# Kernel tuning notes

Measured on AMD Instinct MI355X. Metric: run time of the kernel, lower is better.

Reference implementation:

```python
import math
import jax, jax.numpy as jnp
from jax import lax
import numpy as np

D_MODEL = 1024
BATCH = 8
SEQ = 4096
DEPTH = 4
DEC_BATCH = 2
DEC_SEQ = 16384

N_META = 16
GRID_W = 64
EPS = 1e-6
NEG = -1e30
S5_WIDTH = 256
S5_GROUP = 16
S5_GROUPS = S5_WIDTH // S5_GROUP
S5_STATE = 64
NA_HEADS = 8
NA_HEAD_DIM = 64
NA_WIDTH = NA_HEADS * NA_HEAD_DIM
NA_ROWS = 8
NA_COLS = 16
NA_QBLOCK = 16
NA_KBLOCK = NA_QBLOCK + NA_COLS
HG_HEADS = 4
HG_DK = 64
HG_DV = 64
HG_WIDTH = HG_HEADS * HG_DK
HG_CHUNK = 64
FFN_HIDDEN = -(-8 * D_MODEL // (3 * 256)) * 256
IN_SIZES = [S5_WIDTH, NA_WIDTH, NA_WIDTH, NA_WIDTH, HG_WIDTH, HG_WIDTH, HG_WIDTH, HG_WIDTH, HG_WIDTH, D_MODEL, D_MODEL, D_MODEL]
IN_WIDTH = sum(IN_SIZES)


def rms_norm(x, g):
    xf = x.astype(jnp.float32)
    y = xf * lax.rsqrt(jnp.mean(xf * xf, axis=-1, keepdims=True) + EPS)
    return (y * g.astype(jnp.float32)).astype(x.dtype)


def s5_scan_dir(u, a_re, a_im, log_dt, b_re, b_im, c_re, c_im, reverse):
    dt = jnp.exp(log_dt)[:, None]
    mag = jnp.exp(a_re * dt)
    lbar_re = mag * jnp.cos(a_im * dt)
    lbar_im = mag * jnp.sin(a_im * dt)
    den = a_re * a_re + a_im * a_im
    nr = lbar_re - 1.0
    ni = lbar_im
    z_re = (nr * a_re + ni * a_im) / den
    z_im = (ni * a_re - nr * a_im) / den
    bbar_re = z_re[..., None] * b_re - z_im[..., None] * b_im
    bbar_im = z_re[..., None] * b_im + z_im[..., None] * b_re
    bu_re = jnp.einsum('blgc,gpc->blgp', u, bbar_re)
    bu_im = jnp.einsum('blgc,gpc->blgp', u, bbar_im)
    lr = jnp.broadcast_to(lbar_re, bu_re.shape)
    li = jnp.broadcast_to(lbar_im, bu_re.shape)

    def combine(e1, e2):
        a1r, a1i, b1r, b1i = e1
        a2r, a2i, b2r, b2i = e2
        return (a1r * a2r - a1i * a2i, a1r * a2i + a1i * a2r,
                a2r * b1r - a2i * b1i + b2r, a2r * b1i + a2i * b1r + b2i)

    _, _, xr, xi = lax.associative_scan(combine, (lr, li, bu_re, bu_im), axis=1, reverse=reverse)
    return jnp.einsum('blgp,gcp->blgc', xr, c_re) - jnp.einsum('blgp,gcp->blgc', xi, c_im)


def s5_mixer(u, a_re, a_im, log_dt, b_re, b_im, c_re, c_im, d_skip, w_glu):
    f32 = jnp.float32
    bsz, L, _ = u.shape
    uf = u.astype(f32)
    ug = uf.reshape(bsz, L, S5_GROUPS, S5_GROUP)
    y = (s5_scan_dir(ug, a_re[0].astype(f32), a_im[0].astype(f32), log_dt[0].astype(f32), b_re[0].astype(f32),
                     b_im[0].astype(f32), c_re[0].astype(f32), c_im[0].astype(f32), False)
         + s5_scan_dir(ug, a_re[1].astype(f32), a_im[1].astype(f32), log_dt[1].astype(f32), b_re[1].astype(f32),
                       b_im[1].astype(f32), c_re[1].astype(f32), c_im[1].astype(f32), True))
    y = y.reshape(bsz, L, S5_WIDTH) + d_skip.astype(f32) * uf
    y = jax.nn.gelu(y)
    y = y * jax.nn.sigmoid(y @ w_glu.astype(f32))
    return y.astype(u.dtype)


def neighborhood_attention(q, k, v, rpb):
    bsz, L, _ = q.shape
    n_tok = L - N_META
    rows = n_tok // GRID_W
    kr = min(NA_ROWS, rows)
    scale = NA_HEAD_DIM ** -0.5
    q = q.reshape(bsz, L, NA_HEADS, NA_HEAD_DIM) * scale
    k = k.reshape(bsz, L, NA_HEADS, NA_HEAD_DIM)
    v = v.reshape(bsz, L, NA_HEADS, NA_HEAD_DIM)
    qm, km, vm = q[:, :N_META], k[:, :N_META], v[:, :N_META]
    sm = jnp.einsum('bqhd,bkhd->bhqk', qm, km).astype(jnp.float32)
    om = jnp.einsum('bhqk,bkhd->bqhd', jax.nn.softmax(sm, axis=-1).astype(v.dtype), vm)
    grid = lambda t: t[:, N_META:].reshape(bsz, rows, GRID_W, NA_HEADS, NA_HEAD_DIM)
    qg, kg, vg = grid(q), grid(k), grid(v)
    ncb = GRID_W // NA_QBLOCK
    qcols = np.arange(GRID_W).reshape(ncb, NA_QBLOCK)
    ks = np.clip(np.arange(ncb) * NA_QBLOCK - NA_COLS // 2, 0, GRID_W - NA_KBLOCK)
    kcols = ks[:, None] + np.arange(NA_KBLOCK)
    wstart = np.clip(qcols - NA_COLS // 2, 0, GRID_W - NA_COLS)
    colmask = (kcols[:, None, :] >= wstart[..., None]) & (kcols[:, None, :] < wstart[..., None] + NA_COLS)
    dcol = np.clip(kcols[:, None, :] - qcols[..., None], -(NA_COLS - 1), NA_COLS - 1) + NA_COLS - 1
    mask = np.broadcast_to(colmask[:, :, None, :], (ncb, NA_QBLOCK, kr, NA_KBLOCK)).reshape(ncb, NA_QBLOCK, kr * NA_KBLOCK)
    rpb = rpb.astype(jnp.float32)

    def row_fn(args):
        r, q_row = args
        rs = jnp.clip(r - NA_ROWS // 2, 0, rows - kr)
        k_strip = lax.dynamic_slice_in_dim(kg, rs, kr, axis=1)
        v_strip = lax.dynamic_slice_in_dim(vg, rs, kr, axis=1)
        k_blk = k_strip[:, :, kcols].transpose(0, 2, 1, 3, 4, 5).reshape(bsz, ncb, kr * NA_KBLOCK, NA_HEADS, NA_HEAD_DIM)
        v_blk = v_strip[:, :, kcols].transpose(0, 2, 1, 3, 4, 5).reshape(bsz, ncb, kr * NA_KBLOCK, NA_HEADS, NA_HEAD_DIM)
        q_blk = q_row.reshape(bsz, ncb, NA_QBLOCK, NA_HEADS, NA_HEAD_DIM)
        drow = rs + jnp.arange(kr) - r + NA_ROWS - 1
        bias = rpb[:, drow][:, :, dcol]
        bias = bias.transpose(0, 2, 3, 1, 4).reshape(NA_HEADS, ncb, NA_QBLOCK, kr * NA_KBLOCK)
        s_loc = jnp.einsum('bnqhd,bnkhd->bhnqk', q_blk, k_blk).astype(jnp.float32) + bias
        s_loc = jnp.where(mask, s_loc, NEG)
        s_meta = jnp.einsum('bnqhd,bmhd->bhnqm', q_blk, km).astype(jnp.float32)
        p = jax.nn.softmax(jnp.concatenate([s_meta, s_loc], axis=-1), axis=-1).astype(v.dtype)
        o = (jnp.einsum('bhnqm,bmhd->bnqhd', p[..., :N_META], vm)
             + jnp.einsum('bhnqk,bnkhd->bnqhd', p[..., N_META:], v_blk))
        return o.reshape(bsz, GRID_W, NA_HEADS, NA_HEAD_DIM)

    og = lax.map(row_fn, (jnp.arange(rows), qg.transpose(1, 0, 2, 3, 4)))
    og = og.transpose(1, 0, 2, 3, 4).reshape(bsz, n_tok, NA_WIDTH)
    return jnp.concatenate([om.reshape(bsz, N_META, NA_WIDTH), og], axis=1)


def chunk_recurrence(q, k, v, g):
    bsz, Lp, nh, dk = q.shape
    dv = v.shape[-1]
    nc = Lp // HG_CHUNK
    to_chunks = lambda t: t.reshape(bsz, nc, HG_CHUNK, nh, t.shape[-1]).transpose(1, 0, 3, 2, 4)
    tri = np.tril(np.ones((HG_CHUNK, HG_CHUNK), dtype=bool))[:, :, None]

    def step(S, xs):
        qc, kc, vc, gc = xs
        b = jnp.cumsum(gc, axis=2)
        o_inter = jnp.einsum('bhcd,bhde->bhce', qc * jnp.exp(b), S)
        diff = b[:, :, :, None, :] - b[:, :, None, :, :]
        decay = jnp.where(tri, jnp.exp(jnp.where(tri, diff, 0.0)), 0.0)
        att = jnp.einsum('bhid,bhjd,bhijd->bhij', qc, kc, decay)
        o_intra = jnp.einsum('bhij,bhje->bhie', att, vc)
        b_last = b[:, :, -1:, :]
        S = jnp.exp(b_last[:, :, 0, :, None]) * S + jnp.einsum('bhjd,bhje->bhde', kc * jnp.exp(b_last - b), vc)
        return S, o_inter + o_intra

    S0 = jnp.zeros((bsz, nh, dk, dv), jnp.float32)
    _, o = lax.scan(step, S0, (to_chunks(q), to_chunks(k), to_chunks(v), to_chunks(g)))
    return o.transpose(1, 0, 3, 2, 4).reshape(bsz, Lp, nh, dv)


def hgrn2_mixer(q, f_fwd, f_bwd, i, g_out, lb, onorm_g):
    f32 = jnp.float32
    bsz, L, _ = q.shape
    pad = HG_CHUNK - N_META
    heads = lambda t: jnp.pad(t.astype(f32), ((0, 0), (pad, 0), (0, 0))).reshape(bsz, L + pad, HG_HEADS, -1)
    qh = heads(jax.nn.silu(q.astype(f32)))
    vh = heads(i)
    lb = lb.astype(f32)

    def gates(f):
        ff = f.astype(f32)
        fg = lb + (1.0 - lb) * jax.nn.sigmoid(ff)
        log_f = jnp.log(fg)
        kk = (1.0 - lb) * jax.nn.sigmoid(-ff)
        return heads(kk), heads(log_f)

    kf, gf = gates(f_fwd)
    kb, gb = gates(f_bwd)
    flip = lambda t: jnp.flip(t, axis=1)
    o = chunk_recurrence(qh, kf, vh, gf) + flip(chunk_recurrence(flip(qh), flip(kb), flip(vh), flip(gb)))
    o = o[:, pad:]
    o = o * lax.rsqrt(jnp.mean(o * o, axis=-1, keepdims=True) + EPS) * onorm_g.astype(f32)
    o = o.reshape(bsz, L, HG_WIDTH) * jax.nn.silu(g_out.astype(f32))
    return o.astype(q.dtype)


def hybrid_layer(h, lb, norm1_g, w_in, s5_a_re, s5_a_im, s5_log_dt, s5_b_re, s5_b_im, s5_c_re, s5_c_im,
                 s5_d, s5_w_glu, na_rpb, hg_onorm_g, w_up_a, w_up_b, w_up_c, w_o, norm2_g,
                 w_ffn_gate, w_ffn_up, w_ffn_down):
    xn = rms_norm(h, norm1_g)
    z = xn @ w_in
    (u_a, q_b, k_b, v_b, q_c, f_cf, f_cb, i_c, g_c, gt_a, gt_b, gt_c) = jnp.split(
        z, list(np.cumsum(IN_SIZES)[:-1]), axis=-1)
    y_a = s5_mixer(u_a, s5_a_re, s5_a_im, s5_log_dt, s5_b_re, s5_b_im, s5_c_re, s5_c_im, s5_d, s5_w_glu) @ w_up_a
    y_b = neighborhood_attention(q_b, k_b, v_b, na_rpb) @ w_up_b
    y_c = hgrn2_mixer(q_c, f_cf, f_cb, i_c, g_c, lb, hg_onorm_g) @ w_up_c
    mix = jax.nn.sigmoid(gt_a) * y_a + jax.nn.sigmoid(gt_b) * y_b + jax.nn.sigmoid(gt_c) * y_c
    h = h + mix @ w_o
    hn = rms_norm(h, norm2_g)
    h = h + (jax.nn.silu(hn @ w_ffn_gate) * (hn @ w_ffn_up)) @ w_ffn_down
    return h


def trunk(x, lbs, meta_tokens, norm1_g, w_in, s5_a_re, s5_a_im, s5_log_dt, s5_b_re, s5_b_im, s5_c_re, s5_c_im,
          s5_d, s5_w_glu, na_rpb, hg_onorm_g, w_up_a, w_up_b, w_up_c, w_o, norm2_g,
          w_ffn_gate, w_ffn_up, w_ffn_down, final_norm_g):
    bsz = x.shape[0]
    meta = jnp.broadcast_to(meta_tokens[None].astype(x.dtype), (bsz, N_META, D_MODEL))
    h = jnp.concatenate([meta, x], axis=1)
    for l in range(DEPTH):
        h = hybrid_layer(h, lbs[l], norm1_g[l], w_in[l], s5_a_re[l], s5_a_im[l], s5_log_dt[l], s5_b_re[l],
                         s5_b_im[l], s5_c_re[l], s5_c_im[l], s5_d[l], s5_w_glu[l], na_rpb[l], hg_onorm_g[l],
                         w_up_a[l], w_up_b[l], w_up_c[l], w_o[l], norm2_g[l],
                         w_ffn_gate[l], w_ffn_up[l], w_ffn_down[l])
    h = rms_norm(h, final_norm_g)
# ... rest of the reference not shown
```

## Files before the change

### kernel.hip

```cpp
#include <hip/hip_runtime.h>
#include <hip/hip_cooperative_groups.h>
#include <cstdio>
#include <cstdint>
namespace cg = cooperative_groups;

#define LAS __attribute__((address_space(3)))
typedef unsigned short bf16_t;
typedef short bf16x8 __attribute__((ext_vector_type(8)));
typedef float f32x4 __attribute__((ext_vector_type(4)));
typedef unsigned u32x4 __attribute__((ext_vector_type(4)));
typedef unsigned u32x2 __attribute__((ext_vector_type(2)));

#define WAVE_SYNC() asm volatile("s_waitcnt lgkmcnt(0)" ::: "memory")
__device__ __forceinline__ int opaque_tid() { int t = threadIdx.x; asm volatile("" : "+v"(t)); return t; }

__device__ __forceinline__ unsigned f2bf(float f) { unsigned u = __builtin_bit_cast(unsigned, f); return (u + 0x7fffu + ((u >> 16) & 1u)) >> 16; }
__device__ __forceinline__ unsigned pk2(float lo, float hi) { return f2bf(lo) | (f2bf(hi) << 16); }
__device__ __forceinline__ float bf2f(bf16_t b) { return __builtin_bit_cast(float, (unsigned)b << 16); }
__device__ __forceinline__ float bflo(unsigned w) { return __builtin_bit_cast(float, w << 16); }
__device__ __forceinline__ float bfhi(unsigned w) { return __builtin_bit_cast(float, w & 0xffff0000u); }
__device__ __forceinline__ float sigm(float x) { return 1.f / (1.f + __expf(-x)); }
__device__ __forceinline__ float gelu_tanh(float y) { const float a = 0.7978845608028654f * (y + 0.044715f * y * y * y); const float th = 1.f - 2.f / (__expf(2.f * a) + 1.f); return 0.5f * y * (1.f + th); }
__device__ __forceinline__ u32x4 pack8(f32x4 a, f32x4 b) { u32x4 w; w.x = pk2(a[0], a[1]); w.y = pk2(a[2], a[3]); w.z = pk2(b[0], b[1]); w.w = pk2(b[2], b[3]); return w; }
__device__ __forceinline__ float wave_sum(float v) {
// ... 477 lines not shown
                        for (int r = 0; r < 4; ++r) {
                            const int t = stt * 32 + mt * 16 + fq * 4 + r;
                            const float y = gelu_tanh(yacc[stt][mt][r] + dsk * uv[(stt * 2 + mt) * 4 + r]);
                            zc[(size_t)t * ZW + 512 + g * 16 + fr] = (bf16_t)f2bf(y);
                        }
                    }
                }
        }
    }
}

__device__ __forceinline__ void s5_passB(const Ctx& X, const Grp& gp, int gtid, int GT) {
    const int n = gp.nseq * 2048;
    for (int e = gtid; e < n; e += GT) {
        const int sl = e >> 11, r = e & 2047, dir = r >> 10;
        const float l16r = X.l16[r * 2], l16i = X.l16[r * 2 + 1], l64r = X.l64[r * 2], l64i = X.l64[r * 2 + 1];
        float sr = 0.f, si = 0.f;
        for (int k0 = 0; k0 < gp.nch; k0 += 8) {
            float er[8], ei[8];
#pragma unroll
            for (int j = 0; j < 8; ++j) { const int k = k0 + j; if (k < gp.nch) { const int c = dir ? gp.nch - 1 - k : k; const float* pp = X.s5s + ((size_t)(sl * gp.nch + c) * 2048 + r) * 2; er[j] = pp[0]; ei[j] = pp[1]; } else { er[j] = 0.f; ei[j] = 0.f; } }
#pragma unroll
            for (int j = 0; j < 8; ++j) { const int k = k0 + j; if (k < gp.nch) { const int c = dir ? gp.nch - 1 - k : k; float* pp = X.s5s + ((size_t)(sl * gp.nch + c) * 2048 + r) * 2; pp[0] = sr; pp[1] = si;
                    const float pr = c == 0 ? l16r : l64r, pi = c == 0 ? l16i : l64i;
                    const float nr = pr * sr - pi * si + er[j], ni = pr * si + pi * sr + ei[j]; sr = nr; si = ni; } }
        }
    }
}

typedef short v4i16_t __attribute__((ext_vector_type(4)));
__device__ __forceinline__ v4i16_t vtr16(const LAS unsigned char* p) { return __builtin_amdgcn_ds_read_tr16_b64_v4i16((LAS v4i16_t*)p); }
template <bool OUT>
__device__ __forceinline__ void hg_chunk(const Ctx& X, LAS float* gt, LAS bf16_t* ot, const bf16_t* zc, int T, int ci, int wave, int lane) {
    const int h = wave >> 1, dir = wave & 1;
    float S[64];
    float* U = X.hgu + ((size_t)ci * 8 + wave) * 4096;
    if (OUT) {
#pragma unroll
        for (int d = 0; d < 64; ++d) S[d] = U[d * 64 + lane];
    } else {
#pragma unroll
        for (int d = 0; d < 64; ++d) S[d] = 0.f;
    }
    const float lbv = X.lb[h * 64 + lane], oml = 1.f - lbv; float P = 1.f;
    const int fcol = (dir ? 2304 : 2048) + h * 64 + lane, qcol = 1792 + h * 64 + lane, vcol = 2560 + h * 64 + lane;
    const int ns8 = T >> 3;
    bf16_t rq[8], rf[8], rv[8];
    {
        const int sb0 = dir ? (ns8 - 1) : 0;
#pragma unroll
        for (int j = 0; j < 8; ++j) { const bf16_t* zr = zc + (size_t)(sb0 * 8 + j) * ZW; rq[j] = zr[qcol]; rf[j] = zr[fcol]; rv[j] = zr[vcol]; }
    }
#pragma unroll 1
    for (int s8 = 0; s8 < ns8; ++s8) {
        const int sb = dir ? (ns8 - 1 - s8) : s8;
#pragma unroll
        for (int j = 0; j < 8; ++j) {
            const float q = bf2f(rq[j]), ff = bf2f(rf[j]);
            const float sg = sigm(ff), fg = lbv + oml * sg, kk = oml * (1.f - sg);
            gt[j * 256 + lane] = fg; gt[j * 256 + 64 + lane] = kk; gt[j * 256 + 128 + lane] = q * sigm(q); gt[j * 256 + 192 + lane] = bf2f(rv[j]);
            P *= fg;
        }
        __syncthreads();
        if (s8 + 1 < ns8) {
            const int sbn = dir ? (ns8 - 2 - s8) : s8 + 1;
#pragma unroll
            for (int j = 0; j < 8; ++j) { const bf16_t* zr = zc + (size_t)(sbn * 8 + j) * ZW; rq[j] = zr[qcol]; rf[j] = zr[fcol]; rv[j] = zr[vcol]; }
        }
#pragma unroll 1
        for (int jj = 0; jj < 8; ++jj) {
            const int j = dir ? 7 - jj : jj;
            const LAS float* gj = gt + j * 256;
            const float v = gj[192 + lane];
            float o = 0.f;
#pragma unroll
            for (int d4 = 0; d4 < 16; ++d4) {
                const f32x4 f4 = *(const LAS f32x4*)(gj + d4 * 4), k4 = *(const LAS f32x4*)(gj + 64 + d4 * 4);
#pragma unroll
                for (int i = 0; i < 4; ++i) S[d4 * 4 + i] = f4[i] * S[d4 * 4 + i] + k4[i] * v;
                if (OUT) { const f32x4 q4 = *(const LAS f32x4*)(gj + 128 + d4 * 4);
#pragma unroll
                    for (int i = 0; i < 4; ++i) o += S[d4 * 4 + i] * q4[i]; }
                if ((d4 & 3) == 3) __builtin_amdgcn_sched_barrier(0);
            }
            if (OUT) ot[(sb * 8 + j) * 64 + lane] = (bf16_t)f2bf(o);
        }
        __syncthreads();
    }
    if (!OUT) {
#pragma unroll
        for (int d = 0; d < 64; ++d) U[d * 64 + lane] = S[d];
        X.hgp[((size_t)ci * 8 + wave) * 64 + lane] = P;
    }
}

__device__ __forceinline__ void hg_passA_mfma(const Ctx& X, LAS unsigned char* wl, const bf16_t* zc, int T, int ci, int wave, int lane) {
    const int h = wave >> 1, dir = wave & 1, fq = lane >> 4, l16 = lane & 15, r8 = lane >> 3, pc = lane & 7;
    LAS unsigned char* kl = wl; LAS unsigned char* vl = wl + 4608;
    const float lbv = X.lb[h * 64 + lane], oml = 1.f - lbv;
    const int fcol = (dir ? 2304 : 2048) + h * 64 + lane, vcolb = 2560 + h * 64 + pc * 8;
    f32x4 acc[4][4];
#pragma unroll
    for (int a = 0; a < 4; ++a)
#pragma unroll
        for (int b = 0; b < 4; ++b) acc[a][b] = (f32x4){0.f, 0.f, 0.f, 0.f};
    float run = 1.f;
    const int nh = (T + 31) >> 5;
#pragma unroll 1
    for (int hh = 0; hh < nh; ++hh) {
        const int hb = dir ? hh : (nh - 1 - hh); const int t0 = hb * 32; const int tn = (T - t0) < 32 ? (T - t0) : 32;
        u32x4 vr[4];
#pragma unroll
        for (int i = 0; i < 4; ++i) { const int rr = i * 8 + r8; vr[i] = (u32x4){0u, 0u, 0u, 0u}; if (rr < tn) vr[i] = *(const u32x4*)(zc + (size_t)(t0 + rr) * ZW + vcolb); }
        __syncthreads();
#pragma unroll 1
        for (int bt = 0; bt < 2; ++bt) {
            const int j0 = (dir ? bt : 1 - bt) * 16;
            bf16_t rf[16];
#pragma unroll
            for (int j = 0; j < 16; ++j) { rf[j] = 0; if (j0 + j < tn) rf[j] = zc[(size_t)(t0 + j0 + j) * ZW + fcol]; }
#pragma unroll
            for (int jj = 0; jj < 16; ++jj) {
                const int jl = dir ? jj : 15 - jj; const int j = j0 + jl;
                float kh = 0.f;
                if (j < tn) { const float sg = sigm(bf2f(dir ? rf[jj] : rf[15 - jj])); kh = oml * (1.f - sg) * run; run *= lbv + oml * sg; }
                *(LAS bf16_t*)(kl + j * 144 + lane * 2) = (bf16_t)f2bf(kh);
            }
        }
#pragma unroll
        for (int i = 0; i < 4; ++i) *(LAS u32x4*)(vl + (i * 8 + r8) * 144 + pc * 16) = vr[i];
        __syncthreads();
        const int roff = (4 * fq + (l16 >> 2)) * 144 + (4 * (l16 & 3)) * 2;
        bf16x8 af[4];
#pragma unroll
        for (int mt = 0; mt < 4; ++mt) { const v4i16_t ta = vtr16(kl + roff + mt * 32), tb = vtr16(kl + roff + 16 * 144 + mt * 32); af[mt] = (bf16x8){ta[0], ta[1], ta[2], ta[3], tb[0], tb[1], tb[2], tb[3]}; }
#pragma unroll
        for (int nt = 0; nt < 4; ++nt) {
            const v4i16_t ta = vtr16(vl + roff + nt * 32), tb = vtr16(vl + roff + 16 * 144 + nt * 32);
            const bf16x8 bfv = (bf16x8){ta[0], ta[1], ta[2], ta[3], tb[0], tb[1], tb[2], tb[3]};
#pragma unroll
            for (int mt = 0; mt < 4; ++mt) acc[mt][nt] = __builtin_amdgcn_mfma_f32_16x16x32_bf16(af[mt], bfv, acc[mt][nt], 0, 0, 0);
        }
    }
    float* U = X.hgu + ((size_t)ci * 8 + wave) * 4096 + (4 * fq) * 64 + l16;
#pragma unroll
    for (int mt = 0; mt < 4; ++mt) {
#pragma unroll
        for (int r = 0; r < 4; ++r)
#pragma unroll
            for (int nt = 0; nt < 4; ++nt) U[(16 * mt + r) * 64 + 16 * nt] = acc[mt][nt][r];
        __builtin_amdgcn_sched_barrier(0);
    }
    X.hgp[((size_t)ci * 8 + wave) * 64 + lane] = run;
}

__device__ __forceinline__ void hg_passB(const Ctx& X, const Grp& gp, int gtid, int GT) {
    const int n = gp.nseq * 32768;
    for (int e = gtid; e < n; e += GT) {
        const int sl = e >> 15, r = e & 32767, hd = r >> 12, de = r & 4095, d = de >> 6, dir = hd & 1;
        const size_t cb0 = (size_t)(sl * gp.nch) * 8 + hd; const int cstep = dir ? -8 : 8; const size_t cfirst = dir ? cb0 + (size_t)(gp.nch - 1) * 8 : cb0;
        float s = 0.f;
        float u[2][8], pv[2][8];
#pragma unroll
        for (int j = 0; j < 8; ++j) { u[0][j] = 0.f; pv[0][j] = 0.f; if (j < gp.nch) { const size_t cb = cfirst + (long)j * cstep; u[0][j] = X.hgu[cb * 4096 + de]; pv[0][j] = X.hgp[cb * 64 + d]; } }
        for (int k0 = 0; k0 < gp.nch; k0 += 16) {
#pragma unroll
            for (int hb = 0; hb < 2; ++hb) {
                const int kb = k0 + hb * 8;
                if (kb < gp.nch) {
#pragma unroll
                    for (int j = 0; j < 8; ++j) { const int k = kb + 8 + j; u[1 - hb][j] = 0.f; pv[1 - hb][j] = 0.f; if (k < gp.nch) { const size_t cb = cfirst + (long)k * cstep; u[1 - hb][j] = X.hgu[cb * 4096 + de]; pv[1 - hb][j] = X.hgp[cb * 64 + d]; } }
#pragma unroll
                    for (int j = 0; j < 8; ++j) { const int k = kb + j; if (k < gp.nch) { const size_t cb = cfirst + (long)k * cstep; X.hgu[cb * 4096 + de] = s; s = pv[hb][j] * s + u[hb][j]; } }
                }
            }
        }
    }
}

__device__ __forceinline__ void na_task(const Ctx& X, const float* rpb, const Grp& gp, int sl, int task, bool metaq, int wave, int lane, LAS unsigned char* vl) {
    const int h = wave, fr = lane & 15, fq = lane >> 4;
    const int s = gp.s0 + sl, rows = gp.Lr >> 6;
    int r = 0, n = 0, rs = 0, ks = 0;
    const bf16_t* qptr; bf16_t* optr; size_t ostride = 512;
    if (metaq) { qptr = X.mz + (size_t)(s * 16 + fr) * ZW; optr = X.myb + (size_t)(s * 16) * 512; }
    else {
        r = task >> 2; n = task & 3;
        rs = r - 4; rs = rs < 0 ? 0 : (rs > rows - 8 ? rows - 8 : rs);
        ks = 16 * n - 8; ks = ks < 0 ? 0 : (ks > 32 ? 32 : ks);
        const size_t qrow0 = (size_t)sl * gp.Lr + r * 64 + 16 * n;
        qptr = X.z + (qrow0 + fr) * ZW; optr = X.yb + qrow0 * 512;
    }
    bf16x8 qf[2];
#pragma unroll
    for (int kk = 0; kk < 2; ++kk) qf[kk] = *(const bf16x8*)(qptr + 256 + h * 64 + 32 * kk + 8 * fq);
    f32x4 sc[17];
    {
        const bf16_t* kp = X.mz + (size_t)(s * 16 + fr) * ZW + 768 + h * 64 + 8 * fq;
        f32x4 c = (f32x4){0.f, 0.f, 0.f, 0.f};
#pragma unroll
        for (int kk = 0; kk < 2; ++kk) c = __builtin_amdgcn_mfma_f32_16x16x32_bf16(*(const bf16x8*)(kp + 32 * kk), qf[kk], c, 0, 0, 0);
        sc[0] = c * 0.125f;
    }
    const int qc = 16 * n + fr;
    int wstart = qc - 8; wstart = wstart < 0 ? 0 : (wstart > 48 ? 48 : wstart);
    const size_t krow_base = (size_t)sl * gp.Lr + (size_t)rs * 64 + ks;
    if (!metaq) {
#pragma unroll
        for (int tb = 0; tb < 2; ++tb) {
            bf16x8 kf[8][2]; float bz[8][4];
#pragma unroll
            for (int t4 = 0; t4 < 8; ++t4) {
                const int tt = tb * 8 + t4, kj = tt >> 1, half = tt & 1;
                const bf16_t* kp = X.z + (krow_base + kj * 64 + 16 * half + fr) * ZW + 768 + h * 64 + 8 * fq;
                kf[t4][0] = *(const bf16x8*)kp; kf[t4][1] = *(const bf16x8*)(kp + 32);
            }
#pragma unroll
            for (int t4 = 0; t4 < 8; ++t4) {
                const int tt = tb * 8 + t4, kj = tt >> 1, half = tt & 1;
                const float* rp = rpb + (h * 15 + (rs + kj - r + 7)) * 31;
#pragma unroll
                for (int i = 0; i < 4; ++i) { int dc = ks + 16 * half + 4 * fq + i - qc; dc = dc < -15 ? -15 : (dc > 15 ? 15 : dc); bz[t4][i] = rp[dc + 15]; }
            }
            __builtin_amdgcn_sched_barrier(0);
#pragma unroll
            for (int t4 = 0; t4 < 8; ++t4) {
                const int tt = tb * 8 + t4, half = tt & 1;
                f32x4 c = (f32x4){0.f, 0.f, 0.f, 0.f};
                c = __builtin_amdgcn_mfma_f32_16x16x32_bf16(kf[t4][0], qf[0], c, 0, 0, 0);
                c = __builtin_amdgcn_mfma_f32_16x16x32_bf16(kf[t4][1], qf[1], c, 0, 0, 0);
#pragma unroll
                for (int i = 0; i < 4; ++i) {
                    const int kc = ks + 16 * half + 4 * fq + i;
                    const bool valid = (kc >= wstart) && (kc < wstart + 16);
                    c[i] = valid ? c[i] * 0.125f + bz[t4][i] : -1e30f;
                }
                sc[1 + tt] = c;
            }
            __builtin_amdgcn_sched_barrier(0);
        }
    } else {
#pragma unroll
        for (int tt = 0; tt < 16; ++tt) sc[1 + tt] = (f32x4){-1e30f, -1e30f, -1e30f, -1e30f};
    }
    float mx = -1e30f;
#pragma unroll
    for (int t = 0; t < 17; ++t)
#pragma unroll
        for (int i = 0; i < 4; ++i) mx = fmaxf(mx, sc[t][i]);
    mx = fmaxf(mx, __shfl_xor(mx, 16)); mx = fmaxf(mx, __shfl_xor(mx, 32));
    float sum = 0.f;
#pragma unroll
    for (int t = 0; t < 17; ++t)
#pragma unroll
        for (int i = 0; i < 4; ++i) { const float e = __expf(sc[t][i] - mx); sc[t][i] = e; sum += e; }
    sum += __shfl_xor(sum, 16); sum += __shfl_xor(sum, 32);
    const float inv = 1.f / sum;
    f32x4 oacc[4];
#pragma unroll
    for (int et = 0; et < 4; ++et) oacc[et] = (f32x4){0.f, 0.f, 0.f, 0.f};
    {
        const int r8 = lane >> 3, pc = lane & 7, l16 = lane & 15;
        const int vcol = 1280 + h * 64 + pc * 8;
        u32x4 vreg[8];
#pragma unroll
        for (int i = 0; i < 2; ++i) vreg[i] = *(const u32x4*)(X.mz + (size_t)(s * 16 + i * 8 + r8) * ZW + vcol);
#pragma unroll
        for (int cc = 0; cc < 5; ++cc) {
            if (cc > 0 && metaq) break;
            __syncthreads();
#pragma unroll
            for (int i = 0; i < 8; ++i) if (cc > 0 || i < 2) *(LAS u32x4*)(vl + (i * 8 + r8) * 144 + pc * 16) = vreg[i];
            __syncthreads();
            if (cc < 4 && !metaq) {
#pragma unroll
                for (int i = 0; i < 8; ++i) { const int rr = i * 8 + r8;
                    vreg[i] = *(const u32x4*)(X.z + (krow_base + (size_t)(2 * cc + (rr >> 5)) * 64 + (rr & 31)) * ZW + vcol); }
            }
#pragma unroll
            for (int ksl = 0; ksl < 2; ++ksl) {
                if (cc == 0 && ksl == 1) break;
                const int tt = 4 * (cc - 1) + 2 * ksl;
                f32x4 pa, pb;
                if (cc == 0) { pa = sc[0] * inv; pb = (f32x4){0.f, 0.f, 0.f, 0.f}; } else { pa = sc[1 + tt] * inv; pb = sc[2 + tt] * inv; }
                const bf16x8 pf = __builtin_bit_cast(bf16x8, pack8(pa, pb));
                const LAS unsigned char* rowp = vl + (32 * ksl + 4 * fq + (l16 >> 2)) * 144 + (4 * (l16 & 3)) * 2;
#pragma unroll
                for (int et = 0; et < 4; ++et) {
                    const v4i16_t ta = vtr16(rowp + et * 32);
                    v4i16_t tb = (v4i16_t){0, 0, 0, 0};
                    if (cc > 0) tb = vtr16(rowp + 16 * 144 + et * 32);
                    const bf16x8 vw = (bf16x8){ta[0], ta[1], ta[2], ta[3], tb[0], tb[1], tb[2], tb[3]};
                    oacc[et] = __builtin_amdgcn_mfma_f32_16x16x32_bf16(pf, vw, oacc[et], 0, 0, 0);
                }
            }
        }
    }
#pragma unroll
    for (int et = 0; et < 4; ++et)
#pragma unroll
        for (int i = 0; i < 4; ++i) optr[(size_t)(4 * fq + i) * ostride + h * 64 + et * 16 + fr] = (bf16_t)f2bf(oacc[et][i]);
}

#define XB_TMO      128
#define XB_XCNT(j)  (256  + 64 * (j))
#define XB_XSUB(j)  (1280 + 64 * (j))
// ... 10 lines not shown
__device__ __forceinline__ void xcd_barrier_complete(unsigned* bar, unsigned x, unsigned& nloc, unsigned& nx) {
    const unsigned G = gridDim.x * gridDim.y * gridDim.z;
    unsigned sum, cnt, mine, sp = 0u;
    for (;;) {
        sum = 0u; cnt = 0u; mine = 0u;
#pragma unroll
        for (unsigned j = 0; j < 16; ++j) { const unsigned c = xb_ld(&bar[XB_XCNT(j)]); sum += c; cnt += (c > 0u) ? 1u : 0u; mine = (j == x) ? c : mine; }
        if (sum == G) break;
        __builtin_amdgcn_s_sleep(1);
        if ((++sp & 255u) == 0u) { if (xb_ld(&bar[XB_TMO])) break; if (sp > XB_SPIN_CAP) { atomicAdd(&bar[XB_TMO], 1u); break; } }
    }
    nloc = mine > 0u ? mine : 1u; nx = cnt > 0u ? cnt : 1u;
}
__device__ __forceinline__ void xcd_barrier(unsigned* bar, volatile LAS unsigned* st) {
    asm volatile("s_waitcnt vmcnt(0)" ::: "memory");
    __syncthreads();
    if (threadIdx.x == 0) {
        const unsigned x = xb_xcc_id();
        __builtin_amdgcn_s_waitcnt(0);
        unsigned nloc = st[0], nx = st[1];
        if (nloc == 0u) { xcd_barrier_complete(bar, x, nloc, nx); st[0] = nloc; st[1] = nx; }
        const unsigned old = xb_add(&bar[XB_XSUB(x)], 1u);
        const unsigned gen = old / nloc;
        if (old + 1u == (gen + 1u) * nloc) {
            __builtin_amdgcn_fence(__ATOMIC_RELEASE, "agent");
            asm volatile("s_waitcnt vmcnt(0)" ::: "memory");
            const unsigned og = xb_add(&bar[XB_TOP], 1u);
            const unsigned tg = og / nx;
            if (og + 1u == (tg + 1u) * nx) xb_add(&bar[XB_TOPGEN], 1u);
            else XB_SPIN(xb_ld(&bar[XB_TOPGEN]) == tg, bar);
            __builtin_amdgcn_fence(__ATOMIC_ACQUIRE, "agent");
            xb_add(&bar[XB_XGEN(x)], 1u);
            asm volatile("s_waitcnt vmcnt(0)" ::: "memory");
        } else {
            XB_SPIN(xb_ld(&bar[XB_XGEN(x)]) == gen, bar);
            __builtin_amdgcn_fence(__ATOMIC_ACQUIRE, "agent");
            asm volatile("s_waitcnt vmcnt(0)" ::: "memory");
        }
    }
    __syncthreads();
}
#define GRID_SYNC() xcd_barrier((unsigned*)(KA(ws) + WS_CTL), (volatile LAS unsigned*)(lds + LDS_ST_OFF))
__device__ __forceinline__ Ctx make_ctx(unsigned char* ws) {
    Ctx X;
    X.hb = (bf16_t*)(ws + WS_HB); X.ssq = (float*)(ws + WS_SSQ); X.z = (bf16_t*)(ws + WS_Z); X.yb = (bf16_t*)(ws + WS_YB); X.vt = (bf16_t*)(ws + WS_VT);
    X.hgu = (float*)(ws + WS_HGU); X.hgp = (float*)(ws + WS_HGP); X.s5s = (float*)(ws + WS_S5S); X.w = (bf16_t*)(ws + WS_W);
    X.lbar = (const float*)(ws + WS_TAB + T_LBAR); X.l16 = (const float*)(ws + WS_TAB + T_L16); X.l64 = (const float*)(ws + WS_TAB + T_L64);
    X.bfrag = (const bf16_t*)(ws + WS_TAB + T_BFRAG); X.cfrag = (const bf16_t*)(ws + WS_TAB + T_CFRAG); X.lb = (const float*)(ws + WS_TAB + T_LB);
    X.mh = (float*)(ws + WS_META + M_H); X.mhb = (bf16_t*)(ws + WS_META + M_HB); X.mssq = (float*)(ws + WS_META + M_SSQ); X.mz = (bf16_t*)(ws + WS_META + M_Z);
    X.myb = (bf16_t*)(ws + WS_META + M_YB); X.mvt = (bf16_t*)(ws + WS_META + M_VT); X.mact = (bf16_t*)(ws + WS_META + M_ACT);
    return X;
}

__device__ __forceinline__ bool make_job(unsigned char* ws, float* out, int l, int g, int ph, int j, pg8::Gemm& gm, pg8::UberEpi& ep) {
    const bool mchain = (g == 3) && (l < NLAYER - 1);
    int njobs = 1; bool meta = false; int sub = j;
    if (ph == 0) { njobs = (g == 0) ? 2 : 1; meta = (j == 1); }
    else if (ph == 4) { njobs = (g == 3) ? 2 : 1; meta = (j == 1); }
    else if (ph == 5) { njobs = mchain ? 6 : 3; meta = (j >= 3); sub = j % 3; }
    else { njobs = mchain ? 2 : 1; meta = (j == 1); }
    if (j >= njobs) return false;
    unsigned char* wb = ws + WS_W;
    const size_t r0 = (size_t)g * RG;
    unsigned char* mb = ws + WS_META;
    bf16_t* z = meta ? (bf16_t*)(mb + M_Z) : (bf16_t*)(ws + WS_Z);
    bf16_t* hb = meta ? (bf16_t*)(mb + M_HB) : (bf16_t*)(ws + WS_HB) + r0 * DM;
    float* ssq = meta ? (float*)(mb + M_SSQ) : (float*)(ws + WS_SSQ) + r0 * 4;
    float* h = meta ? (float*)(mb + M_H) : out + r0 * DM;
    bf16_t* yb = meta ? (bf16_t*)(mb + M_YB) : (bf16_t*)(ws + WS_YB);
    bf16_t* vt = meta ? (bf16_t*)(mb + M_VT) : (bf16_t*)(ws + WS_VT);
    bf16_t* act = meta ? (bf16_t*)(mb + M_ACT) : (bf16_t*)(ws + WS_Z);
    gm.M = meta ? 256 : RG;
    ep.i0 = 0; ep.p0 = nullptr; ep.p1 = nullptr; ep.p2 = nullptr;
    if (ph == 0) { gm.A = hb; gm.lda = DM; gm.Bt = (const bf16_t*)(wb + W_IN); gm.N = ZN; gm.K = DM; ep.mode = 0; ep.p0 = (unsigned char*)z; ep.p1 = (unsigned char*)ssq; ep.p2 = (unsigned char*)vt; ep.i0 = meta ? 256 : VTLD; }
    else if (ph == 4) { gm.A = z + 512; gm.lda = ZW; gm.Bt = (const bf16_t*)(wb + W_GLU); gm.N = 256; gm.K = 256; ep.mode = 1; ep.p0 = (unsigned char*)z; }
    else if (ph == 5) {
        gm.N = DM; ep.p0 = (unsigned char*)z;
        if (sub == 0) { gm.A = yb; gm.lda = 512; gm.Bt = (const bf16_t*)(wb + W_UPB); gm.K = 512; ep.mode = 2; ep.i0 = 4096; }
        else if (sub == 1) { gm.A = z + 256; gm.lda = ZW; gm.Bt = (const bf16_t*)(wb + W_UPC); gm.K = 256; ep.mode = 3; ep.i0 = 5120; }
        else { gm.A = z; gm.lda = ZW; gm.Bt = (const bf16_t*)(wb + W_UPA); gm.K = 256; ep.mode = 3; ep.i0 = 3072; }
    }
    else if (ph == 6) { gm.A = z + 1024; gm.lda = ZW; gm.Bt = (const bf16_t*)(wb + W_O); gm.N = DM; gm.K = DM; ep.mode = 4; ep.p0 = (unsigned char*)h; ep.p1 = (unsigned char*)hb; ep.p2 = (unsigned char*)ssq; }
    else if (ph == 7) { gm.A = hb; gm.lda = DM; gm.Bt = (const bf16_t*)(wb + W_GU); gm.N = 2 * FFH; gm.K = DM; ep.mode = 5; ep.p0 = (unsigned char*)act; ep.p1 = (unsigned char*)ssq; }
    else { gm.A = act; gm.lda = FFH; gm.Bt = (const bf16_t*)(wb + W_DN); gm.N = DM; gm.K = FFH; ep.mode = 4; ep.p0 = (unsigned char*)h; ep.p1 = (unsigned char*)hb; ep.p2 = (unsigned char*)ssq; }
    return true;
}

__device__ __forceinline__ void prologue(int G) {
    const int tid_ = opaque_tid(); const int lane = tid_ & 63, gw = blockIdx.x * 8 + __builtin_amdgcn_readfirstlane(tid_ >> 6), NGW = G * 8;
    const Ctx X = make_ctx(((unsigned char*)KA(ws)));
    for (int row = gw; row < RMAIN + 256; row += NGW) {
        const bool ismeta = row >= RMAIN; const int mr = row - RMAIN;
        const float* src = ismeta ? (mr < 160 ? KAF(meta_tokens) + (size_t)(mr & 15) * DM : nullptr) : (row < 32768 ? KAF(x_prompt) + (size_t)row * DM : KAF(x_sample) + (size_t)(row - 32768) * DM);
        float* hd = ismeta ? X.mh + (size_t)mr * DM : ((float*)KA(out)) + (size_t)row * DM;
        bf16_t* hbd = ismeta ? X.mhb + (size_t)mr * DM : X.hb + (size_t)row * DM;
        float* sq = ismeta ? X.mssq + (size_t)mr * 4 : X.ssq + (size_t)row * 4;
        float ss = 0.f;
#pragma unroll
        for (int j = 0; j < 4; ++j) {
            f32x4 v = (f32x4){0.f, 0.f, 0.f, 0.f}; if (src) v = *(const f32x4*)(src + j * 256 + lane * 4);
            *(f32x4*)(hd + j * 256 + lane * 4) = v;
            *(u32x2*)(hbd + j * 256 + lane * 4) = (u32x2){pk2(v[0], v[1]), pk2(v[2], v[3])};
            ss += (v[0] * v[0] + v[1] * v[1]) + (v[2] * v[2] + v[3] * v[3]);
        }
        ss = wave_sum(ss);
        if (lane < 4) sq[lane] = lane == 0 ? ss : 0.f;
    }
}

__device__ __forceinline__ void mixer_phase_A(int l, int g, LAS unsigned char* lds, int G, int bid) {
    const int tid_ = opaque_tid(); const int lane = tid_ & 63, wave = __builtin_amdgcn_readfirstlane(tid_ >> 6);
    const Ctx X = make_ctx(((unsigned char*)KA(ws))); const Grp gp = make_grp(g);
    const float* rpb = KAF(rpb) + (size_t)l * 8 * 15 * 31; const float* s5d = KAF(s5_d) + l * 256;
    const int nna = gp.nseq * (gp.Lr / 16), nmq = gp.nseq, nct = gp.nseq * (gp.nch - 1);
    const int ntask = nna + nmq + 2 * nct;
    const bool xmap = (nna % 256 == 0) && ((volatile LAS unsigned*)(lds + LDS_ST_OFF))[4] != 0u;
    if (xmap) {
        const int xcc = (int)((volatile LAS unsigned*)(lds + LDS_ST_OFF))[2], xrk = (int)((volatile LAS unsigned*)(lds + LDS_ST_OFF))[3];
        const int per = gp.Lr / 16, nx = nna / 8, rounds = nna / 256;
        for (int i = 0; i < rounds; ++i) { const int t = xcc * nx + xrk + 32 * i; na_task(X, rpb, gp, t / per, t % per, false, wave, lane, lds + wave * 9216); }
    }
    for (int t = bid + (xmap ? nna : 0); t < ntask; t += G) {
        __syncthreads();
        if (t < nna) { const int per = gp.Lr / 16; na_task(X, rpb, gp, t / per, t % per, false, wave, lane, lds + wave * 9216); }
        else if (t < nna + nmq) { na_task(X, rpb, gp, t - nna, 0, true, wave, lane, lds + wave * 9216); }
        else {
            const int u = t - nna - nmq; const bool isS5 = u < nct; const int v = isS5 ? u : u - nct;
            const int sl = v / (gp.nch - 1), c1 = v % (gp.nch - 1) + 1;
            for (int c = (c1 == 1 ? 0 : c1); c <= c1; ++c) {
                __syncthreads();
                const int ci = sl * gp.nch + c; const int T = c == 0 ? 16 : 64;
                bf16_t* zc = c == 0 ? X.mz + (size_t)((gp.s0 + sl) * 16) * ZW : X.z + ((size_t)sl * gp.Lr + 64 * (c - 1)) * ZW;
                if (isS5) s5_chunk<false>(X, s5d, (LAS float*)(lds + wave * 16896), zc, T, ci, wave, lane);
                else hg_passA_mfma(X, lds + wave * 9216, zc, T, ci, wave, lane);
            }
        }
    }
}

__device__ __forceinline__ void mixer_phase_C(int l, int g, LAS unsigned char* lds, int G, int bid) {
    const int tid_ = opaque_tid(); const int lane = tid_ & 63, wave = __builtin_amdgcn_readfirstlane(tid_ >> 6);
    const Ctx X = make_ctx(((unsigned char*)KA(ws))); const Grp gp = make_grp(g);
    const float* s5d = KAF(s5_d) + l * 256; const float* ong = KAF(onorm_g) + l * 64;
    const int nct = gp.nseq * (gp.nch - 1);
    for (int t = bid; t < 2 * nct; t += G) {
        const bool isS5 = t < nct; const int v = isS5 ? t : t - nct;
        const int sl = v / (gp.nch - 1), c1 = v % (gp.nch - 1) + 1;
        for (int c = (c1 == 1 ? 0 : c1); c <= c1; ++c) {
            __syncthreads();
            const int ci = sl * gp.nch + c; const int T = c == 0 ? 16 : 64;
            bf16_t* zc = c == 0 ? X.mz + (size_t)((gp.s0 + sl) * 16) * ZW : X.z + ((size_t)sl * gp.Lr + 64 * (c - 1)) * ZW;
            if (isS5) s5_chunk<true>(X, s5d, (LAS float*)(lds + wave * 16896), zc, T, ci, wave, lane);
            else {
                hg_chunk<true>(X, (LAS float*)(lds + wave * 8192), (LAS bf16_t*)(lds + 65536 + wave * 8192), zc, T, ci, wave, lane);
                __syncthreads();
                const int h = wave >> 1, half = wave & 1;
                const LAS bf16_t* of = (const LAS bf16_t*)(lds + 65536 + (2 * h) * 8192); const LAS bf16_t* ob = (const LAS bf16_t*)(lds + 65536 + (2 * h + 1) * 8192);
                const float gn = ong[lane];
                const int tt0 = half * (T / 2);
                float gov[32];
#pragma unroll
                for (int i = 0; i < 32; ++i) { gov[i] = 0.f; if (i < T / 2) gov[i] = bf2f(zc[(size_t)(tt0 + i) * ZW + 2816 + h * 64 + lane]); }
#pragma unroll
                for (int i = 0; i < 32; ++i) {
                    if (i < T / 2) {
                        const int tt = tt0 + i;
                        const float o = bf2f(of[tt * 64 + lane]) + bf2f(ob[tt * 64 + lane]);
                        const float ms = wave_sum(o * o) * (1.0f / 64.0f);
                        const float go = gov[i];
                        zc[(size_t)tt * ZW + 256 + h * 64 + lane] = (bf16_t)f2bf(o * rsqrtf(ms + 1e-6f) * gn * (go * sigm(go)));
                    }
                }
            }
        }
    }
}

__global__ void __launch_bounds__(512, 2) fwd_kernel(Args a) {
    extern __shared__ __attribute__((aligned(16))) unsigned char lds_raw[];
    LAS unsigned char* lds = (LAS unsigned char*)lds_raw;
    const int G = gridDim.x, bid = blockIdx.x;

    if (threadIdx.x < 2) ((volatile LAS unsigned*)(lds + LDS_ST_OFF))[threadIdx.x] = 0u;
    if (threadIdx.x == 0) { const unsigned xc = xb_xcc_id(); const unsigned rk = xb_add((unsigned*)(KA(ws) + WS_CTL) + XB_XCNT(xc), 1u);
        ((volatile LAS unsigned*)(lds + LDS_ST_OFF))[2] = xc; ((volatile LAS unsigned*)(lds + LDS_ST_OFF))[3] = rk; }
    __syncthreads();
    prologue(G);

    for (int l = 0; l < NLAYER; ++l) {
        __syncthreads();
        { const Ctx X = make_ctx(((unsigned char*)KA(ws))); prep_layer(X, l, lds, G); }
        if (l == 0) { asm volatile("s_waitcnt vmcnt(0)" ::: "memory"); __syncthreads(); cg::this_grid().sync(); }
        GRID_SYNC();
        if (l == 0) {
            if (threadIdx.x == 0) { unsigned* bar = (unsigned*)(KA(ws) + WS_CTL); bool ok = (G == 256);
                for (int j = 0; j < 16; ++j) { const unsigned c = xb_ld(&bar[XB_XCNT(j)]); ok = ok && (c == (j < 8 ? 32u : 0u)); }
                ((volatile LAS unsigned*)(lds + LDS_ST_OFF))[4] = ok ? 1u : 0u; }
            __syncthreads();
        }
        for (int g = 0; g < 4; ++g) {
            for (int ph = 0; ph < 9; ++ph) {
                if (ph == 1) mixer_phase_A(l, g, lds, G, bid);
                else if (ph == 2) { const Ctx X = make_ctx(((unsigned char*)KA(ws))); const Grp gp = make_grp(g); const int gtid = bid * 512 + opaque_tid(), GT = G * 512; s5_passB(X, gp, gtid, GT); hg_passB(X, gp, GT - 1 - gtid, GT); }
                else if (ph == 3) mixer_phase_C(l, g, lds, G, bid);
                else {
                    for (int j = 0; j < 6; ++j) {
                        pg8::Gemm gm; pg8::UberEpi ep;
                        if (!make_job(((unsigned char*)KA(ws)), ((float*)KA(out)), l, g, ph, j, gm, ep)) break;
                        pg8::StaticOrder SO; SO.init(gm.M, gm.N, G, bid);
                        pg8::gemm_phase(lds, gm, SO, ep);
                    }
                }
                GRID_SYNC();
            }
        }
    }
    {
        const float* ssq = (const float*)(((unsigned char*)KA(ws)) + WS_SSQ);
        const int tid_ = opaque_tid(); const int lane = tid_ & 63, wave = __builtin_amdgcn_readfirstlane(tid_ >> 6);
        for (int row = bid * 8 + wave; row < RMAIN; row += G * 8) {
            const float rs = pg8::row_rstd(ssq, row);
            float* hp = ((float*)KA(out)) + (size_t)row * DM;
#pragma unroll
            for (int j = 0; j < 4; ++j) {
                f32x4 v = *(const f32x4*)(hp + j * 256 + lane * 4); const f32x4 gv = *(const f32x4*)(KAF(final_g) + j * 256 + lane * 4);
                v = v * rs * gv; *(f32x4*)(hp + j * 256 + lane * 4) = v;
            }
        }
    }
}

extern "C" void kernel_launch(void* const* d_in, const int* in_sizes, int n_in, void* d_out, int out_size, void* d_ws, size_t ws_size, hipStream_t stream) {
    static int grid = 0;
    if (grid == 0) {
        int dev = 0, cus = 0, per_cu = 0;
        (void)hipGetDevice(&dev);
        (void)hipDeviceGetAttribute(&cus, hipDeviceAttributeMultiprocessorCount, dev);
        (void)hipFuncSetAttribute((const void*)fwd_kernel, hipFuncAttributeMaxDynamicSharedMemorySize, LDS_BYTES);
        (void)hipOccupancyMaxActiveBlocksPerMultiprocessor(&per_cu, (const void*)fwd_kernel, 512, LDS_BYTES);
        (void)hipGetLastError();
        if (ws_size < WS_TOTAL) fprintf(stderr, "kernel_launch: workspace too small: %zu < %zu\n", ws_size, (size_t)WS_TOTAL);
        grid = cus > 0 ? cus : 256;
    }
    (void)hipMemsetAsync((char*)d_ws + WS_CTL, 0, CTL_BYTES, stream);
    Args a{};
    const float** pp = (const float**)&a;
    for (int i = 0; i < 26; ++i) pp[i] = (const float*)d_in[i];
    a.out = (float*)d_out; a.ws = (unsigned char*)d_ws;
    void* args[] = {&a};
    hipError_t e = hipLaunchCooperativeKernel((const void*)fwd_kernel, dim3(grid), dim3(512), args, LDS_BYTES, stream);
    if (e != hipSuccess) fprintf(stderr, "cooperative launch failed: %s\n", hipGetErrorString(e));
}
```

Before: 18.09 ms.

## Rewrite HGRN2 pass-C chunk recurrence as blocked MFMA sub-chunk computation

Replaces the per-chunk HGRN2 output pass with an MFMA-based version. Each 64-token chunk is processed in 16-token sub-chunks: intra-subchunk attention-like products, an inter-state contribution from the carried state held in registers, and a state update, all as bf16 MFMA tiles. This removes the scalar sequential recurrence from the pass. In exchange the state is rounded to bf16 inside the MFMAs, and each sub-chunk adds block-wide syncs and extra LDS staging.

Measured after the change: 16.91 ms. -6.6%, faster.

```diff
diff --git a/kernel.hip b/kernel.hip
--- a/kernel.hip
+++ b/kernel.hip
@@ -653,6 +653,96 @@
         __builtin_amdgcn_sched_barrier(0);
     }
     X.hgp[((size_t)ci * 8 + wave) * 64 + lane] = run;
+}
+
+__device__ __forceinline__ void hg_passC_mfma(const Ctx& X, LAS unsigned char* wl, LAS bf16_t* ot, const bf16_t* zc, int T, int ci, int wave, int lane) {
+    const int h = wave >> 1, dir = wave & 1, fq = lane >> 4, l16 = lane & 15, r8 = lane >> 3, pc = lane & 7;
+    LAS unsigned char* ql = wl; LAS unsigned char* kl = wl + 2304; LAS unsigned char* vl = wl + 4608; LAS float* pl = (LAS float*)(wl + 6912);
+    const float lbv = X.lb[h * 64 + lane], oml = 1.f - lbv;
+    const int fcol = (dir ? 2304 : 2048) + h * 64 + lane, qcol = 1792 + h * 64 + lane, vcolb = 2560 + h * 64 + pc * 8;
+    f32x4 sa[4][4];
+    {
+        const float* U = X.hgu + ((size_t)ci * 8 + wave) * 4096 + (4 * fq) * 64 + l16;
+#pragma unroll
+        for (int mt = 0; mt < 4; ++mt) {
+#pragma unroll
+            for (int r = 0; r < 4; ++r)
+#pragma unroll
+                for (int nt = 0; nt < 4; ++nt) sa[mt][nt][r] = U[(16 * mt + r) * 64 + 16 * nt];
+            __builtin_amdgcn_sched_barrier(0);
+        }
+    }
+    const int nsc = T >> 4;
+#pragma unroll 1
+    for (int sc = 0; sc < nsc; ++sc) {
+        const int I = dir ? (nsc - 1 - sc) : sc;
+        bf16_t rq[16], rf[16];
+#pragma unroll
+        for (int i = 0; i < 16; ++i) { const int tok = 16 * I + (dir ? 15 - i : i); rq[i] = zc[(size_t)tok * ZW + qcol]; rf[i] = zc[(size_t)tok * ZW + fcol]; }
+        u32x4 vr[2];
+#pragma unroll
+        for (int i8 = 0; i8 < 2; ++i8) { const int i = i8 * 8 + r8; const int tok = 16 * I + (dir ? 15 - i : i); vr[i8] = *(const u32x4*)(zc + (size_t)tok * ZW + vcolb); }
+        __syncthreads();
+        float c = 1.f;
+#pragma unroll
+        for (int i = 0; i < 16; ++i) {
+            const float q = bf2f(rq[i]), sg = sigm(bf2f(rf[i]));
+            c *= lbv + oml * sg;
+            *(LAS bf16_t*)(ql + i * 144 + lane * 2) = (bf16_t)f2bf(q * sigm(q) * c);
+            *(LAS bf16_t*)(kl + i * 144 + lane * 2) = (bf16_t)f2bf(oml * (1.f - sg) / c);
+        }
+        pl[lane] = c;
+#pragma unroll
+        for (int i8 = 0; i8 < 2; ++i8) *(LAS u32x4*)(vl + (i8 * 8 + r8) * 144 + pc * 16) = vr[i8];
+        __syncthreads();
+        f32x4 at = (f32x4){0.f, 0.f, 0.f, 0.f};
+#pragma unroll
+        for (int ks = 0; ks < 2; ++ks) at = __builtin_amdgcn_mfma_f32_16x16x32_bf16(*(const LAS bf16x8*)(kl + l16 * 144 + (32 * ks + 8 * fq) * 2), *(const LAS bf16x8*)(ql + l16 * 144 + (32 * ks + 8 * fq) * 2), at, 0, 0, 0);
+#pragma unroll
+        for (int r = 0; r < 4; ++r) if (4 * fq + r > l16) at[r] = 0.f;
+        const bf16x8 atf = __builtin_bit_cast(bf16x8, pack8(at, (f32x4){0.f, 0.f, 0.f, 0.f}));
+        const int roff = (4 * fq + (l16 >> 2)) * 144 + (4 * (l16 & 3)) * 2;
+        f32x4 oT[4];
+#pragma unroll
+        for (int et = 0; et < 4; ++et) {
+            const v4i16_t tv = vtr16(vl + roff + et * 32);
+            const bf16x8 vf = (bf16x8){tv[0], tv[1], tv[2], tv[3], 0, 0, 0, 0};
+            oT[et] = __builtin_amdgcn_mfma_f32_16x16x32_bf16(vf, atf, (f32x4){0.f, 0.f, 0.f, 0.f}, 0, 0, 0);
+        }
+#pragma unroll
+        for (int kp = 0; kp < 2; ++kp) {
+            const u32x2 q0 = *(const LAS u32x2*)(ql + l16 * 144 + (32 * kp + 4 * fq) * 2), q1 = *(const LAS u32x2*)(ql + l16 * 144 + (32 * kp + 16 + 4 * fq) * 2);
+            const bf16x8 qfr = __builtin_bit_cast(bf16x8, (u32x4){q0.x, q0.y, q1.x, q1.y});
+#pragma unroll
+            for (int nt = 0; nt < 4; ++nt) {
+                const bf16x8 sf = __builtin_bit_cast(bf16x8, pack8(sa[2 * kp][nt], sa[2 * kp + 1][nt]));
+                oT[nt] = __builtin_amdgcn_mfma_f32_16x16x32_bf16(sf, qfr, oT[nt], 0, 0, 0);
+            }
+        }
+        {
+            const int tok = 16 * I + (dir ? 15 - l16 : l16);
+#pragma unroll
+            for (int et = 0; et < 4; ++et)
+#pragma unroll
+                for (int r = 0; r < 4; ++r) ot[tok * 64 + 16 * et + 4 * fq + r] = (bf16_t)f2bf(oT[et][r]);
+        }
+        bf16x8 kf[4];
+#pragma unroll
+        for (int mt = 0; mt < 4; ++mt) { const v4i16_t tk = vtr16(kl + roff + mt * 32); kf[mt] = (bf16x8){tk[0], tk[1], tk[2], tk[3], 0, 0, 0, 0}; }
+#pragma unroll
+        for (int nt = 0; nt < 4; ++nt) {
+            const v4i16_t tv = vtr16(vl + roff + nt * 32);
+            const bf16x8 vf = (bf16x8){tv[0], tv[1], tv[2], tv[3], 0, 0, 0, 0};
+#pragma unroll
+            for (int mt = 0; mt < 4; ++mt) sa[mt][nt] = __builtin_amdgcn_mfma_f32_16x16x32_bf16(kf[mt], vf, sa[mt][nt], 0, 0, 0);
+        }
+#pragma unroll
+        for (int mt = 0; mt < 4; ++mt) {
+            const f32x4 p4 = *(const LAS f32x4*)(pl + 16 * mt + 4 * fq);
+#pragma unroll
+            for (int nt = 0; nt < 4; ++nt) sa[mt][nt] = sa[mt][nt] * p4;
+        }
+    }
 }
 
 __device__ __forceinline__ void hg_passB(const Ctx& X, const Grp& gp, int gtid, int GT) {
@@ -969,7 +1059,7 @@
             bf16_t* zc = c == 0 ? X.mz + (size_t)((gp.s0 + sl) * 16) * ZW : X.z + ((size_t)sl * gp.Lr + 64 * (c - 1)) * ZW;
             if (isS5) s5_chunk<true>(X, s5d, (LAS float*)(lds + wave * 16896), zc, T, ci, wave, lane);
             else {
-                hg_chunk<true>(X, (LAS float*)(lds + wave * 8192), (LAS bf16_t*)(lds + 65536 + wave * 8192), zc, T, ci, wave, lane);
+                hg_passC_mfma(X, lds + wave * 7168, (LAS bf16_t*)(lds + 65536 + wave * 8192), zc, T, ci, wave, lane);
                 __syncthreads();
                 const int h = wave >> 1, half = wave & 1;
                 const LAS bf16_t* of = (const LAS bf16_t*)(lds + 65536 + (2 * h) * 8192); const LAS bf16_t* ob = (const LAS bf16_t*)(lds + 65536 + (2 * h + 1) * 8192);
```
